# Kernel optimization log

Measured on AMD Instinct MI355X. Metric: run time of the kernel, lower is better.

Reference implementation:

```python
import math
import jax, jax.numpy as jnp
from jax import lax

D_MODEL = 1024
BATCH = 2
SEQ = 8192
DEPTH = 1
DEC_BATCH = 16
DEC_SEQ = 32
PAST_LEN = 2048

CHUNK = 64
EPS = 1e-6
DN_HEADS = 8
DN_DK = 128
DN_DV = 128
DN_QK = DN_HEADS * DN_DK
DN_V = DN_HEADS * DN_DV
DN_CONV_CH = 2 * DN_QK + DN_V
CONV_W = 4
MLA_HEADS = 8
QK_NOPE = 128
QK_ROPE = 64
QK_HEAD = QK_NOPE + QK_ROPE
V_HEAD = 128
KV_RANK = 512
MLA_Q = MLA_HEADS * QK_HEAD
MLA_V = MLA_HEADS * V_HEAD
ROPE_THETA = 10000.0
Q_BLOCK = 128
IN_WIDTHS = (DN_CONV_CH, DN_V, DN_HEADS, DN_HEADS, MLA_Q, KV_RANK, QK_ROPE, MLA_V, D_MODEL, D_MODEL)
IN_WIDTH = DN_CONV_CH + DN_V + 2 * DN_HEADS + MLA_Q + KV_RANK + QK_ROPE + MLA_V + 2 * D_MODEL


def _rms(x, gain):
    xf = x.astype(jnp.float32)
    y = xf * lax.rsqrt(jnp.mean(xf * xf, axis=-1, keepdims=True) + EPS)
    return (y * gain.astype(jnp.float32)).astype(x.dtype)


def _l2norm(x):
    return x * lax.rsqrt(jnp.sum(x * x, axis=-1, keepdims=True) + EPS)


def _rope(x, pos):
    half = QK_ROPE // 2
    inv = ROPE_THETA ** (-jnp.arange(half, dtype=jnp.float32) / half)
    ang = pos.astype(jnp.float32)[:, None] * inv
    ang = ang.reshape(ang.shape[0], *([1] * (x.ndim - 3)), half)
    cos, sin = jnp.cos(ang), jnp.sin(ang)
    xf = x.astype(jnp.float32)
    x1, x2 = xf[..., :half], xf[..., half:]
    return jnp.concatenate([x1 * cos - x2 * sin, x2 * cos + x1 * sin], axis=-1).astype(x.dtype)


def _split_in(proj):
    idx, s = [], 0
    for w in IN_WIDTHS[:-1]:
        s += w
        idx.append(s)
    return jnp.split(proj, idx, axis=-1)


def _short_conv(u, buf, w_conv):
    full = jnp.concatenate([buf, u], axis=1)
    T = u.shape[1]
    out = full[:, 0:T] * w_conv[0]
    for i in range(1, CONV_W):
        out = out + full[:, i:i + T] * w_conv[i]
    return jax.nn.silu(out), full[:, -(CONV_W - 1):]


def _gated_delta(q, k, v, g, beta, s0):
    B, T, H, _ = q.shape
    C = min(CHUNK, T)
    N = T // C
    qc, kc, vc = [jnp.moveaxis(a.reshape(B, N, C, H, a.shape[-1]), 3, 2) for a in (q, k, v)]
    gc, bc = [jnp.moveaxis(a.reshape(B, N, C, H), 3, 2) for a in (g, beta)]
    gcum = jnp.cumsum(gc, axis=-1)
    tri_incl = jnp.tril(jnp.ones((C, C), bool))
    tri_strict = jnp.tril(jnp.ones((C, C), bool), -1)
    decay = jnp.exp(jnp.where(tri_incl, gcum[..., :, None] - gcum[..., None, :], -jnp.inf))
    kb = kc * bc[..., None]
    L = jnp.where(tri_strict, jnp.einsum('bnhid,bnhjd->bnhij', kb, kc) * decay, 0.0)
    eye = jnp.eye(C, dtype=q.dtype)
    tinv = lax.linalg.triangular_solve(eye + L, jnp.broadcast_to(eye, L.shape), left_side=True, lower=True)
    eg = jnp.exp(gcum)
    w = tinv @ (kb * eg[..., None])
    u = tinv @ (vc * bc[..., None])
    attn = jnp.einsum('bnhid,bnhjd->bnhij', qc, kc) * decay
    qg = qc * eg[..., None]
    kd = kc * jnp.exp(gcum[..., -1:] - gcum)[..., None]
    glast = jnp.exp(gcum[..., -1])

    def step(S, xs):
        w_, u_, qg_, attn_, kd_, gl_ = xs
        vnew = u_ - w_ @ S
        o = qg_ @ S + attn_ @ vnew
        S = S * gl_[..., None, None] + jnp.swapaxes(kd_, -1, -2) @ vnew
        return S, o

    xs = tuple(jnp.moveaxis(a, 1, 0) for a in (w, u, qg, attn, kd, glast))
    S, o = lax.scan(step, s0, xs)
    o = jnp.moveaxis(jnp.moveaxis(o, 0, 1), 2, 3).reshape(B, T, H, v.shape[-1])
    return o, S


def _deltanet(qkv_raw, beta_raw, alpha_raw, conv_buf, s0, p):
    qkv, conv_new = _short_conv(qkv_raw, conv_buf, p['w_conv'])
    B, T, _ = qkv.shape
    f32 = jnp.float32
    q, k, v = jnp.split(qkv.astype(f32), [DN_QK, 2 * DN_QK], axis=-1)
    q = _l2norm(q.reshape(B, T, DN_HEADS, DN_DK)) * (DN_DK ** -0.5)
    k = _l2norm(k.reshape(B, T, DN_HEADS, DN_DK))
    v = v.reshape(B, T, DN_HEADS, DN_DV)
    beta = jax.nn.sigmoid(beta_raw.astype(f32))
    g = -jnp.exp(p['a_log'].astype(f32)) * jax.nn.softplus(alpha_raw.astype(f32) + p['dt_bias'].astype(f32))
    o, S = _gated_delta(q, k, v, g, beta, s0.astype(f32))
    o = _rms(o, p['dn_out_norm'])
    return o.reshape(B, T, DN_V).astype(qkv_raw.dtype), conv_new, S.astype(qkv_raw.dtype)


def _attend(qn, qr, qpos, kn, kr, v, kpos):
    s = jnp.einsum('bqhd,bkhd->bhqk', qn, kn) + jnp.einsum('bqhd,bkd->bhqk', qr, kr)
    s = s.astype(jnp.float32) * (QK_HEAD ** -0.5)
    mask = (kpos[None, :] // CHUNK) <= (qpos[:, None] // CHUNK)
    s = jnp.where(mask, s, -jnp.inf)
    pr = jax.nn.softmax(s, axis=-1).astype(v.dtype)
    return jnp.einsum('bhqk,bkhd->bqhd', pr, v)


def _mla(q_raw, ckv_raw, kr_raw, pos, past_ckv, past_kr, p):
    B, T, _ = q_raw.shape
    q = q_raw.reshape(B, T, MLA_HEADS, QK_HEAD)
    q_nope = _rms(q[..., :QK_NOPE], p['q_nope_norm'])
    q_rope = _rope(_rms(q[..., QK_NOPE:], p['q_rope_norm']), pos)
    ckv_new = _rms(ckv_raw, p['kv_norm'])
    kr_new = _rope(_rms(kr_raw, p['k_rope_norm']), pos)
    if past_ckv is None:
        ckv_all, kr_all, kpos = ckv_new, kr_new, pos
    else:
        ckv_all = jnp.concatenate([past_ckv, ckv_new], axis=1)
        kr_all = jnp.concatenate([past_kr, kr_new], axis=1)
        kpos = jnp.concatenate([jnp.arange(past_ckv.shape[1]), pos])
    Tk = ckv_all.shape[1]
    k_nope = _rms((ckv_all @ p['w_uk']).reshape(B, Tk, MLA_HEADS, QK_NOPE), p['k_nope_norm'])
    v = (ckv_all @ p['w_uv']).reshape(B, Tk, MLA_HEADS, V_HEAD)
    qb = Q_BLOCK if T % Q_BLOCK == 0 else T
    nb = T // qb
    qn_b = jnp.moveaxis(q_nope.reshape(B, nb, qb, MLA_HEADS, QK_NOPE), 1, 0)
    qr_b = jnp.moveaxis(q_rope.reshape(B, nb, qb, MLA_HEADS, QK_ROPE), 1, 0)
    qp_b = pos.reshape(nb, qb)
    o = lax.map(lambda a: _attend(a[0], a[1], a[2], k_nope, kr_all, v, kpos), (qn_b, qr_b, qp_b))
    o = jnp.moveaxis(o, 0, 1).reshape(B, T, MLA_V)
    return o, ckv_new, kr_new


def _layer(x, c, pos, conv_buf, s0, past_ckv, past_kr, p):
    B = x.shape[0]
    mod = c @ p['w_ada'] + p['b_ada']
    shift, scale, gate = jnp.split(mod, 3, axis=-1)
    h = _rms(x, p['norm_gain']) * (1 + scale[:, None, :]) + shift[:, None, :]
    (qkv_raw, z_a, beta_raw, alpha_raw, q_raw, ckv_raw, kr_raw, z_b, g_a, g_b) = _split_in(h @ p['w_in'])
    if conv_buf is None:
        conv_buf = jnp.zeros((B, CONV_W - 1, DN_CONV_CH), x.dtype)
    if s0 is None:
        s0 = jnp.zeros((B, DN_HEADS, DN_DK, DN_DV), jnp.float32)
    o_a, conv_new, s_new = _deltanet(qkv_raw, beta_raw, alpha_raw, conv_buf, s0, p)
    o_b, ckv_new, kr_new = _mla(q_raw, ckv_raw, kr_raw, pos, past_ckv, past_kr, p)
    u_a = o_a * jax.nn.silu(z_a)
    u_b = o_b * jax.nn.silu(z_b)
    merged = jax.nn.sigmoid(g_a) * (u_a @ p['w_o_dn']) + jax.nn.sigmoid(g_b) * (u_b @ p['w_o_mla'])
    y = x + gate[:, None, :] * (merged @ p['w_out'])
    return y, conv_new, s_new, ckv_new, kr_new


def setup_inputs(seed: int = 0) -> dict:
    key = jax.random.key(seed)
    ks = jax.random.split(key, 32)
    f32 = jnp.float32

    def nrm(k, shape, scale):
        return jax.random.normal(k, shape, f32) * scale

    def gain(k, n):
        return 1.0 + 0.05 * jax.random.normal(k, (DEPTH, n), f32)

    dt = jnp.exp(jax.random.uniform(ks[12], (DEPTH, DN_HEADS), f32, math.log(1e-3), math.log(1e-1)))
    return {
        'x_prompt': nrm(ks[0], (BATCH, SEQ, D_MODEL), 1.0),
        'x_sample': nrm(ks[1], (DEC_BATCH, DEC_SEQ, D_MODEL), 1.0),
        'c_prompt': nrm(ks[2], (BATCH, D_MODEL), 1.0),
        'c_sample': nrm(ks[3], (DEC_BATCH, D_MODEL), 1.0),
        'cache_ckv': nrm(ks[4], (DEPTH, DEC_BATCH, PAST_LEN, KV_RANK), 1.0),
        'cache_krope': nrm(ks[5], (DEPTH, DEC_BATCH, PAST_LEN, QK_ROPE), 1.0),
        'state_delta': nrm(ks[6], (DEPTH, DEC_BATCH, DN_HEADS, DN_DK, DN_DV), 0.1),
        'state_conv': nrm(ks[7], (DEPTH, DEC_BATCH, CONV_W - 1, DN_CONV_CH), 1.0),
        'norm_gain': gain(ks[8], D_MODEL),
        'w_ada': nrm(ks[9], (DEPTH, D_MODEL, 3 * D_MODEL), 0.5 * D_MODEL ** -0.5),
        'b_ada': nrm(ks[10], (DEPTH, 3 * D_MODEL), 0.01),
        'w_in': nrm(ks[11], (DEPTH, D_MODEL, IN_WIDTH), D_MODEL ** -0.5),
        'w_conv': nrm(ks[13], (DEPTH, CONV_W, DN_CONV_CH), CONV_W ** -0.5),
        'a_log': jnp.log(jax.random.uniform(ks[14], (DEPTH, DN_HEADS), f32, 1.0, 16.0)),
        'dt_bias': dt + jnp.log(-jnp.expm1(-dt)),
        'dn_out_norm': gain(ks[15], DN_DV),
        'q_nope_norm': gain(ks[16], QK_NOPE),
        'q_rope_norm': gain(ks[17], QK_ROPE),
        'k_nope_norm': gain(ks[18], QK_NOPE),
        'k_rope_norm': gain(ks[19], QK_ROPE),
        'kv_norm': gain(ks[20], KV_RANK),
        'w_uk': nrm(ks[21], (DEPTH, KV_RANK, MLA_HEADS * QK_NOPE), KV_RANK ** -0.5),
        'w_uv': nrm(ks[22], (DEPTH, KV_RANK, MLA_V), KV_RANK ** -0.5),
        'w_o_dn': nrm(ks[23], (DEPTH, DN_V, D_MODEL), DN_V ** -0.5),
        'w_o_mla': nrm(ks[24], (DEPTH, MLA_V, D_MODEL), MLA_V ** -0.5),
        'w_out': nrm(ks[25], (DEPTH, D_MODEL, D_MODEL), D_MODEL ** -0.5),
    }


def reference(x_prompt, x_sample, c_prompt, c_sample, cache_ckv, cache_krope, state_delta, state_conv,
              norm_gain, w_ada, b_ada, w_in, w_conv, a_log, dt_bias, dn_out_norm,
              q_nope_norm, q_rope_norm, k_nope_norm, k_rope_norm, kv_norm,
              w_uk, w_uv, w_o_dn, w_o_mla, w_out):
    pos_p = jnp.arange(x_prompt.shape[1])
    pos_s = cache_ckv.shape[2] + jnp.arange(x_sample.shape[1])
    yp, ys = x_prompt, x_sample
    ckv_p, kr_p, sd_p, cv_p = [], [], [], []
    ckv_s, kr_s, sd_s, cv_s = [], [], [], []
    for l in range(DEPTH):
        p = dict(norm_gain=norm_gain[l], w_ada=w_ada[l], b_ada=b_ada[l], w_in=w_in[l], w_conv=w_conv[l],
                 a_log=a_log[l], dt_bias=dt_bias[l], dn_out_norm=dn_out_norm[l],
                 q_nope_norm=q_nope_norm[l], q_rope_norm=q_rope_norm[l], k_nope_norm=k_nope_norm[l],
                 k_rope_norm=k_rope_norm[l], kv_norm=kv_norm[l], w_uk=w_uk[l], w_uv=w_uv[l],
                 w_o_dn=w_o_dn[l], w_o_mla=w_o_mla[l], w_out=w_out[l])
        yp, cvp, sdp, kvp, krp = _layer(yp, c_prompt, pos_p, None, None, None, None, p)
        ys, cvs, sds, kvs, krs = _layer(ys, c_sample, pos_s, state_conv[l], state_delta[l],
                                        cache_ckv[l], cache_krope[l], p)
        ckv_p.append(kvp); kr_p.append(krp); sd_p.append(sdp); cv_p.append(cvp)
        ckv_s.append(kvs); kr_s.append(krs); sd_s.append(sds); cv_s.append(cvs)
    new_ckv_p, new_kr_p = jnp.stack(ckv_p), jnp.stack(kr_p)
# ... rest of the reference not shown
```

## Files before the change

### kernel.hip

```cpp
#include <hip/hip_runtime.h>
#include <hip/hip_cooperative_groups.h>
#include <cstdio>
#include <cstdint>
namespace cg = cooperative_groups;
namespace pg8 {
#define PG8_LAS __attribute__((address_space(3)))
typedef unsigned short bf16_t;
typedef short bf16x8 __attribute__((ext_vector_type(8)));
typedef float f32x4 __attribute__((ext_vector_type(4)));
typedef unsigned u32x4 __attribute__((ext_vector_type(4)));
constexpr int BM = 256, BK = 64, HALF = 128, HTB = HALF * BK * 2  , STAGE_BYTES = 8 * HTB, NXCD = 8, WGM = 8;

__host__ __device__ __forceinline__ int lds_byte(int r, int c) { const int st = (r >> 4) * 2 + (c >> 5), rr = r & 15, cc = c & 31, ob = rr * 64 + cc * 2; return st * 1024 + (ob ^ (((ob >> 9) & 1) << 5)); }
__host__ __device__ __forceinline__ void stage_rc(int b, int& R, int& C) { const int st = b / 1024, sb = b % 1024, swz = sb ^ (((sb >> 9) & 1) << 5); R = (st >> 1) * 16 + swz / 64; C = (st & 1) * 32 + (swz % 64) / 2; }
__host__ __device__ __forceinline__ int perm32(int rho) { const int n = rho >> 4, i = rho & 15; return 8 * (i >> 2) + 4 * n + (i & 3); }

struct Unit { int pm, pn; };
struct Gemm { const bf16_t* A; const bf16_t* As; const bf16_t* A2; const bf16_t* A2s; const bf16_t* Bt; int M, N, K, lda, ldb, pm_split, nt1; };

struct StaticOrder {
    int nM, nN, nwg, G, c;
    __host__ __device__ void init(int M, int N, int G_, int c_) { nM = M / BM; nN = N / BM; nwg = nM * nN; G = G_; c = c_; }
    __host__ __device__ bool next(int i, Unit& u) const {
        const long L = (long)i * G + c; if (L >= nwg) return false;
// ... 394 lines not shown
    for (int row = gw; row < nrows; row += NGW) { bf16_t* k = KN + (size_t)row * 1024 + lane * 16; float f[16]; unpack8(*(const u32x4*)k, f); unpack8(*(const u32x4*)(k + 8), f + 8);
        float ss = 0.f;
#pragma unroll
        for (int e = 0; e < 16; ++e) ss += f[e] * f[e];
        ss += __shfl_xor(ss, 1); ss += __shfl_xor(ss, 2); ss += __shfl_xor(ss, 4);
        const float rn = rsqrtf(ss * (1.f / 128.f) + EPS);
#pragma unroll
        for (int e = 0; e < 16; ++e) f[e] *= rn * p.in[I_KNN][(lane & 7) * 16 + e];
        *(u32x4*)k = pack8(f); *(u32x4*)(k + 8) = pack8(f + 8); }
}
__device__ __forceinline__ void build_sample_kv(const Params& p, int wid, int lane) {
    const int gw = blockIdx.x * 8 + wid, NGW = gridDim.x * 8;
    bf16_t* CA = (bf16_t*)(p.ws + W_CKVALL); bf16_t* KA = (bf16_t*)(p.ws + W_KRALL);
    for (int R = gw; R < MKS; R += NGW) { const int b = R / TKS, t = R - b * TKS;
        if (t < 2048) { const float* s = p.in[I_CCKV] + ((size_t)b * 2048 + t) * 512 + lane * 8; const f32x4 a = *(const f32x4*)s, c = *(const f32x4*)(s + 4);
            u32x4 w; w.x = pk2(a.x, a.y); w.y = pk2(a.z, a.w); w.z = pk2(c.x, c.y); w.w = pk2(c.z, c.w); *(u32x4*)(CA + (size_t)R * 512 + lane * 8) = w;
            KA[(size_t)R * 64 + lane] = f2bf(p.in[I_CKR][((size_t)b * 2048 + t) * 64 + lane]); }
        else { const int lr = b * 32 + t - 2048; *(u32x4*)(CA + (size_t)R * 512 + lane * 8) = *(const u32x4*)((const bf16_t*)(p.ws + W_CKVS) + (size_t)lr * 512 + lane * 8);
            KA[(size_t)R * 64 + lane] = ((const bf16_t*)(p.ws + W_KRS))[(size_t)lr * 64 + lane]; } }
}
#define MFMA32(a, b, c) __builtin_amdgcn_mfma_f32_32x32x16_bf16((a), (b), (c), 0, 0, 0)
#define MFMA16(a, b, c) __builtin_amdgcn_mfma_f32_16x16x32_bf16((a), (b), (c), 0, 0, 0)
constexpr int AT_KR = 17408, AT_KB = 26624, AT_BUF = 45056;
template <bool SAMPLE>
__device__ __forceinline__ void attn_unit(LAS unsigned char* lds, const bf16_t* Q, int ldq, const bf16_t* KN, int ldkn, const bf16_t* KR, const bf16_t* VT, int ldvt,
                                          int ntiles, int limit, bool active, bf16_t* UB, int tid, int lane) {
    const int r = lane & 31, hh = lane >> 5;
    bf16x8 qf[12];
#pragma unroll
    for (int s = 0; s < 12; ++s) qf[s] = active ? *(const bf16x8*)(Q + (size_t)r * ldq + 16 * s + 8 * hh) : (bf16x8){0, 0, 0, 0, 0, 0, 0, 0};
    f32x16 o[4];
#pragma unroll
    for (int d = 0; d < 4; ++d)
#pragma unroll
        for (int e = 0; e < 16; ++e) o[d][e] = 0.f;
    float m_run = -__builtin_inff(), l_run = 0.f;
    const int wv = __builtin_amdgcn_readfirstlane(tid >> 6);
    unsigned aoff[6];
#pragma unroll
    for (int i_ = 0; i_ < 6; ++i_) { const int ch_ = wv + 8 * i_; unsigned o_ = 0;
        if (ch_ < 17) { const int sg_ = ch_ * 64 + lane, row_ = sg_ / 17; int c_ = sg_ - row_ * 17; c_ = c_ > 15 ? 15 : c_; o_ = (unsigned)(row_ * ldkn + c_ * 8) * 2u; }
        else if (ch_ < 26) { const int sg_ = (ch_ - 17) * 64 + lane, row_ = sg_ / 9; int c_ = sg_ - row_ * 9; c_ = c_ > 7 ? 7 : c_; o_ = (unsigned)(row_ * 64 + c_ * 8) * 2u; }
        else if (ch_ < 44) { const int sg_ = (ch_ - 26) * 64 + lane, row_ = sg_ / 9; int c_ = sg_ - row_ * 9; c_ = c_ > 7 ? 7 : c_; o_ = (unsigned)(row_ * ldvt + c_ * 8) * 2u; }
        aoff[i_] = o_; }
#define AT_ISSUE(j, buf) do { LAS unsigned char* b_ = lds + (buf) * AT_BUF; const char* kn_ = (const char*)KN + (size_t)(j) * 128 * ldkn; const char* kr_ = (const char*)KR + (size_t)(j) * 8192; const char* vt_ = (const char*)VT + (size_t)(j) * 128; \
        _Pragma("unroll") for (int i_ = 0; i_ < 6; ++i_) { const int ch_ = wv + 8 * i_; unsigned o_ = aoff[i_]; asm volatile("" : "+v"(o_)); \
        if (ch_ < 17) __builtin_amdgcn_global_load_lds((const unsigned*)(kn_ + o_), (LAS unsigned*)(b_ + ch_ * 1024), 16, 0, 0); \
// ... 26 lines not shown
#pragma unroll
            for (int e = 0; e < 16; ++e) { s0[e] = __builtin_amdgcn_exp2f(s0[e] - mn); s1[e] = __builtin_amdgcn_exp2f(s1[e] - mn); ps += s0[e] + s1[e]; }
            l_run = l_run * alpha + ps;
#pragma unroll
            for (int d = 0; d < 4; ++d)
#pragma unroll
                for (int e = 0; e < 16; ++e) o[d][e] *= alpha;
            bf16x8 pf[4];
#pragma unroll
            for (int sp = 0; sp < 4; ++sp) { const int hf = sp & 1; u32x4 w;
                if (sp < 2) { w.x = pk2(s0[8 * hf + 0], s0[8 * hf + 1]); w.y = pk2(s0[8 * hf + 2], s0[8 * hf + 3]); w.z = pk2(s0[8 * hf + 4], s0[8 * hf + 5]); w.w = pk2(s0[8 * hf + 6], s0[8 * hf + 7]); }
                else        { w.x = pk2(s1[8 * hf + 0], s1[8 * hf + 1]); w.y = pk2(s1[8 * hf + 2], s1[8 * hf + 3]); w.z = pk2(s1[8 * hf + 4], s1[8 * hf + 5]); w.w = pk2(s1[8 * hf + 6], s1[8 * hf + 7]); }
                pf[sp] = __builtin_bit_cast(bf16x8, w); }
#pragma unroll
            for (int d = 0; d < 4; ++d) { __builtin_amdgcn_sched_barrier(0);
#pragma unroll
                for (int sp = 0; sp < 4; ++sp) { const LAS unsigned char* va = vb + (32 * d + r) * 144 + (16 * sp + 4 * hh) * 2;
                    const u32x2 lo = *(const LAS u32x2*)va, hi = *(const LAS u32x2*)(va + 16); const u32x4 w = {lo.x, lo.y, hi.x, hi.y};
                    o[d] = MFMA32(__builtin_bit_cast(bf16x8, w), pf[sp], o[d]); } }
        }
        __syncthreads();
    }
#undef AT_ISSUE
    if (active) {
        const float lt = l_run + __shfl_xor(l_run, 32), inv = 1.f / lt;
        int r2 = r, h2 = hh; asm volatile("" : "+v"(r2), "+v"(h2));
        char* ub = (char*)UB;
#pragma unroll
        for (int d = 0; d < 4; ++d)
#pragma unroll
            for (int g4 = 0; g4 < 4; ++g4) { bf16_t* up = (bf16_t*)(ub + (unsigned)(r2 * 1024 + 32 * d + 8 * g4 + 4 * h2) * 2u); const u32x2 z = *(const u32x2*)up;
                const float z0 = bflo(z.x), z1 = bfhi(z.x), z2 = bflo(z.y), z3 = bfhi(z.y);
                u32x2 w; w.x = pk2(o[d][4 * g4 + 0] * inv * siluf_(z0), o[d][4 * g4 + 1] * inv * siluf_(z1)); w.y = pk2(o[d][4 * g4 + 2] * inv * siluf_(z2), o[d][4 * g4 + 3] * inv * siluf_(z3));
                *(u32x2*)up = w; }
    }
}
__device__ __forceinline__ void attn_prompt_phase(const Params& p, LAS unsigned char* lds, int tid, int wid, int lane) {
    const int G = gridDim.x, bx = blockIdx.x; const int vcu = (G % 8 == 0) ? (bx % 8) * (G / 8) + bx / 8 : bx;
    for (int item = vcu; item < 512; item += G) {
        const int pr = item & 255, bh = pr >> 4, pi = pr & 15, qb = item < 256 ? 31 - pi : pi, b = bh >> 3, h = bh & 7;
        const size_t tok0 = (size_t)b * 8192; const int q0 = qb * 256 + wid * 32;
        attn_unit<false>(lds, (const bf16_t*)(p.ws + W_QP) + (tok0 + q0) * 1536 + h * 192, 1536, (const bf16_t*)(p.ws + W_KN) + tok0 * 1024 + h * 128, 1024,
                         (const bf16_t*)(p.ws + W_KRP) + tok0 * 64, (const bf16_t*)(p.ws + W_VT) + (size_t)(h * 128) * MP + tok0, MP,
                         4 * qb + 4, 4 * qb + (wid >> 1), true, (bf16_t*)(p.ws + W_UBP) + (tok0 + q0) * 1024 + h * 128, tid, lane);
    }
}
__device__ __forceinline__ void attn_sample_phase(const Params& p, LAS unsigned char* lds, int tid, int wid, int lane) {
    const int G = gridDim.x, bx = blockIdx.x; const int vcu = (G % 8 == 0) ? (bx % 8) * (G / 8) + bx / 8 : bx;
    for (int item = vcu; item < 128; item += G) { const int b = item >> 3, h = item & 7; const size_t tok0 = (size_t)b * TKS;
        attn_unit<true>(lds, (const bf16_t*)(p.ws + W_QS) + (size_t)(b * 32) * 1536 + h * 192, 1536, (const bf16_t*)(p.ws + W_KNS) + tok0 * 1024 + h * 128, 1024,
                        (const bf16_t*)(p.ws + W_KRALL) + tok0 * 64, (const bf16_t*)(p.ws + W_VTS) + (size_t)(h * 128) * MKS + tok0, MKS,
                        33, 33, wid == 0, (bf16_t*)(p.ws + W_UBS) + (size_t)(b * 32) * 1024 + h * 128, tid, lane);
    }
}
constexpr int PR_KH = 0, PR_QH = 17408, PR_KT = 34816, PR_KT0 = 53248, PR_VT0 = 71680, PR_LM = 90112, PR_TB = 107520, PR_TBE = 116736, PR_AT = 125952, PR_VEC = 134144, PR_TL = 135168;
__device__ __forceinline__ void prep_conv(const Params& p, float (&acc)[16], int part, bool smp, bool valid, int b, int h, int n, int row, int cg, size_t grow0) {
    const bf16_t* QKV = (const bf16_t*)(p.ws + W_QKV); const bf16_t* HALO = (const bf16_t*)(p.ws + W_HALO);
    const int col0 = part * 1024 + h * 128 + cg * 16;
#pragma unroll
    for (int e = 0; e < 16; ++e) acc[e] = 0.f;
#pragma unroll 1
    for (int i = 0; i < 4; ++i) { const int tt = row - 3 + i; float x[16];
#pragma unroll
        for (int e = 0; e < 16; ++e) x[e] = 0.f;
        if (valid) {
            if (tt >= 0 || (!smp && n > 0)) { const bf16_t* s = tt >= 0 ? QKV + (grow0 + tt) * 3072 + col0 : HALO + (((size_t)(b * 128 + n - 1)) * 3 + (tt + 3)) * 3072 + col0;
                unpack8(*(const u32x4*)s, x); unpack8(*(const u32x4*)(s + 8), x + 8); }
            else if (smp) { const float* s = p.in[I_SC] + ((size_t)b * 3 + (tt + 3)) * 3072 + col0;
#pragma unroll
                for (int e = 0; e < 4; ++e) { const f32x4 v = *(const f32x4*)(s + 4 * e); x[4 * e] = v.x; x[4 * e + 1] = v.y; x[4 * e + 2] = v.z; x[4 * e + 3] = v.w; } }
        }
        const float* wc = p.in[I_WCONV] + (size_t)i * 3072 + col0;
#pragma unroll
        for (int e = 0; e < 4; ++e) { const f32x4 w = *(const f32x4*)(wc + 4 * e); acc[4 * e] += x[4 * e] * w.x; acc[4 * e + 1] += x[4 * e + 1] * w.y; acc[4 * e + 2] += x[4 * e + 2] * w.z; acc[4 * e + 3] += x[4 * e + 3] * w.w; }
        if (i == 3) {
            float* o = nullptr;
            if (!smp && n == 127 && row >= 61) o = p.out + O_CVP + ((size_t)b * 3 + (row - 61)) * 3072 + col0;
            if (smp && row >= 29 && row < 32) o = p.out + O_CVS + ((size_t)b * 3 + (row - 29)) * 3072 + col0;
            if (o) {
#pragma unroll
                for (int e = 0; e < 4; ++e) *(f32x4*)(o + 4 * e) = (f32x4){x[4 * e], x[4 * e + 1], x[4 * e + 2], x[4 * e + 3]}; }
        }
    }
#pragma unroll
    for (int e = 0; e < 16; ++e) acc[e] = siluf_(acc[e]);
}
__device__ __forceinline__ void prep_unit(const Params& p, LAS unsigned char* lds, int u, int tid, int wid, int lane) {
    const bool smp = u >= 2048; int b, h, n;
    if (!smp) { b = u >> 10; h = (u >> 7) & 7; n = u & 127; } else { b = (u - 2048) >> 3; h = (u - 2048) & 7; n = 0; }
    const int row = tid >> 3, cg = tid & 7; const bool valid = !smp || row < 32;
    const size_t grow0 = smp ? (size_t)MP + b * 32 : (size_t)b * 8192 + n * 64;
    bf16_t* QKV = (bf16_t*)(p.ws + W_QKV);
    LAS float* gv = (LAS float*)(lds + PR_VEC); LAS float* betav = gv + 64; LAS float* gcv = gv + 128;
    if (wid == 0) { float g = 0.f, bt = 0.f;
        if (!smp || lane < 32) { const float* ba = (const float*)(p.ws + W_BA) + (grow0 + lane) * 16; bt = sigmoidf_(ba[h]); const float xx = ba[8 + h] + p.in[I_DTB][h];
            const float sp = xx > 20.f ? xx : log1pf(__expf(xx)); g = -__expf(p.in[I_ALOG][h]) * sp; }
        betav[lane] = bt; float c = g;
#pragma unroll
        for (int o = 1; o < 64; o <<= 1) { const float t = __shfl_up(c, o); if (lane >= o) c += t; }
        gcv[lane] = c; }
    __syncthreads();
    const float gc = gcv[row], eg = __expf(gc), ed = __expf(gcv[63] - gc);
    bf16_t* dq; if (!smp) dq = QKV + (grow0 + row) * 3072 + h * 128 + cg * 16; else dq = (bf16_t*)(p.ws + W_SQKV) + (size_t)(u - 2048) * 3 * 8192 + row * 128 + cg * 16;
    const size_t pstep = smp ? 8192 : 1024;
    LAS bf16_t* KH = (LAS bf16_t*)(lds + PR_KH); LAS bf16_t* QH = (LAS bf16_t*)(lds + PR_QH); LAS bf16_t* KT = (LAS bf16_t*)(lds + PR_KT); LAS bf16_t* KT0 = (LAS bf16_t*)(lds + PR_KT0); LAS bf16_t* VT0 = (LAS bf16_t*)(lds + PR_VT0);
    {   float a[16]; prep_conv(p, a, 0, smp, valid, b, h, n, row, cg, grow0);
        float sq = 0.f;
#pragma unroll
        for (int e = 0; e < 16; ++e) sq += a[e] * a[e];
        sq += __shfl_xor(sq, 1); sq += __shfl_xor(sq, 2); sq += __shfl_xor(sq, 4);
        const float rq = rsqrtf(sq + EPS) * 0.08838834764831845f;
#pragma unroll
        for (int e = 0; e < 16; ++e) a[e] *= rq;
        __syncthreads();
        *(LAS u32x4*)(QH + row * 136 + cg * 16) = pack8(a); *(LAS u32x4*)(QH + row * 136 + cg * 16 + 8) = pack8(a + 8);
#pragma unroll
        for (int e = 0; e < 16; ++e) a[e] *= eg;
        *(u32x4*)dq = pack8(a); *(u32x4*)(dq + 8) = pack8(a + 8); }
    {   float a[16]; prep_conv(p, a, 1, smp, valid, b, h, n, row, cg, grow0);
        float sk = 0.f;
#pragma unroll
        for (int e = 0; e < 16; ++e) sk += a[e] * a[e];
        sk += __shfl_xor(sk, 1); sk += __shfl_xor(sk, 2); sk += __shfl_xor(sk, 4);
        const float rk = rsqrtf(sk + EPS);
#pragma unroll
        for (int e = 0; e < 16; ++e) a[e] *= rk;
        __syncthreads();
        *(LAS u32x4*)(KH + row * 136 + cg * 16) = pack8(a); *(LAS u32x4*)(KH + row * 136 + cg * 16 + 8) = pack8(a + 8);
#pragma unroll
        for (int e = 0; e < 16; ++e) { KT[(cg * 16 + e) * 72 + row] = f2bf(a[e] * ed); KT0[(cg * 16 + e) * 72 + row] = f2bf(a[e]); } }
    {   float a[16]; prep_conv(p, a, 2, smp, valid, b, h, n, row, cg, grow0);
        __syncthreads();
#pragma unroll
        for (int e = 0; e < 16; ++e) VT0[(cg * 16 + e) * 72 + row] = f2bf(a[e]); }
    __syncthreads();
    {
        const LAS unsigned char* KHb = lds + PR_KH; const LAS unsigned char* QHb = lds + PR_QH; const int c = lane & 15, g = lane >> 4, mi = wid >> 1;
        f32x4 kk[2], qk[2];
#pragma unroll
        for (int j = 0; j < 2; ++j) { kk[j] = (f32x4){0.f, 0.f, 0.f, 0.f}; qk[j] = kk[j]; }
#pragma unroll
        for (int s = 0; s < 4; ++s) { const bf16x8 aK = *(const LAS bf16x8*)(KHb + (16 * mi + c) * 272 + (32 * s + 8 * g) * 2), aQ = *(const LAS bf16x8*)(QHb + (16 * mi + c) * 272 + (32 * s + 8 * g) * 2);
#pragma unroll
            for (int j = 0; j < 2; ++j) { const int nj = 2 * (wid & 1) + j; const bf16x8 bK = *(const LAS bf16x8*)(KHb + (16 * nj + c) * 272 + (32 * s + 8 * g) * 2);
                kk[j] = MFMA16(aK, bK, kk[j]); qk[j] = MFMA16(aQ, bK, qk[j]); } }
        LAS float* LM = (LAS float*)(lds + PR_LM); LAS bf16_t* ATs = (LAS bf16_t*)(lds + PR_AT);
#pragma unroll
        for (int j = 0; j < 2; ++j) { const int cj = 16 * (2 * (wid & 1) + j) + c; const float gj = gcv[cj];
#pragma unroll
            for (int e = 0; e < 4; ++e) { const int ri = 16 * mi + 4 * g + e; const float dec = (cj <= ri) ? __expf(gcv[ri] - gj) : 0.f;
                LM[ri * 68 + cj] = (cj < ri) ? betav[ri] * kk[j][e] * dec : 0.f; ATs[ri * 64 + cj] = f2bf(qk[j][e] * dec); } }
    }
    __syncthreads();
    if (wid == 0) {
        const LAS float* LM = (const LAS float*)(lds + PR_LM); LAS float* TL = (LAS float*)(lds + PR_TL); LAS bf16_t* TBs = (LAS bf16_t*)(lds + PR_TB); LAS bf16_t* TBe = (LAS bf16_t*)(lds + PR_TBE); const float bc = betav[lane], bce = bc * __expf(gcv[lane]);
        for (int i = 0; i < 64; ++i) { float a0 = (i == lane) ? 1.f : 0.f, a1 = 0.f, a2 = 0.f, a3 = 0.f; int j = 0;
            for (; j + 4 <= i; j += 4) { const f32x4 l4 = *(const LAS f32x4*)(LM + i * 68 + j);
                a0 -= l4.x * TL[j * 64 + lane]; a1 -= l4.y * TL[(j + 1) * 64 + lane]; a2 -= l4.z * TL[(j + 2) * 64 + lane]; a3 -= l4.w * TL[(j + 3) * 64 + lane]; }
            for (; j < i; ++j) a0 -= LM[i * 68 + j] * TL[j * 64 + lane];
            const float a = (a0 + a1) + (a2 + a3); TL[i * 64 + lane] = a; TBs[i * 72 + lane] = f2bf(a * bc); TBe[i * 72 + lane] = f2bf(a * bce); }
    }
    __syncthreads();
    {
        const int c = lane & 15, g = lane >> 4;
        f32x4 aw[4], au[4];
#pragma unroll
        for (int mb = 0; mb < 4; ++mb) { aw[mb] = (f32x4){0.f, 0.f, 0.f, 0.f}; au[mb] = aw[mb]; }
#pragma unroll
        for (int s = 0; s < 2; ++s) { const bf16x8 bk = *(const LAS bf16x8*)(lds + PR_KT0 + (16 * wid + c) * 144 + (32 * s + 8 * g) * 2), bv = *(const LAS bf16x8*)(lds + PR_VT0 + (16 * wid + c) * 144 + (32 * s + 8 * g) * 2);
#pragma unroll
            for (int mb = 0; mb < 4; ++mb) { aw[mb] = MFMA16(*(const LAS bf16x8*)(lds + PR_TBE + (16 * mb + c) * 144 + (32 * s + 8 * g) * 2), bk, aw[mb]);
                au[mb] = MFMA16(*(const LAS bf16x8*)(lds + PR_TB + (16 * mb + c) * 144 + (32 * s + 8 * g) * 2), bv, au[mb]); } }
        char* wb = smp ? (char*)((bf16_t*)(p.ws + W_SQKV) + (size_t)(u - 2048) * 3 * 8192 + 8192 + 16 * wid) : (char*)(QKV + grow0 * 3072 + 1024 + h * 128 + 16 * wid);
        const unsigned rs = smp ? 128u : 3072u, us = smp ? 8192u * 2u : 1024u * 2u;
#pragma unroll
        for (int mb = 0; mb < 4; ++mb)
#pragma unroll
            for (int e = 0; e < 4; ++e) { const unsigned off = ((unsigned)(16 * mb + 4 * g + e) * rs + (unsigned)c) * 2u; *(bf16_t*)(wb + off) = f2bf(aw[mb][e]); *(bf16_t*)(wb + us + off) = f2bf(au[mb][e]); }
    }
    {   bf16_t* KDT = (bf16_t*)(p.ws + W_KDT) + (size_t)u * 8192; bf16_t* ATG = (bf16_t*)(p.ws + W_TB) + (size_t)u * 4096;
#pragma unroll
        for (int i = 0; i < 2; ++i) { const int pc = tid + 512 * i, r = pc >> 3, c = pc & 7; *(u32x4*)(KDT + r * 64 + c * 8) = *(const LAS u32x4*)(lds + PR_KT + r * 144 + c * 16); }
        { const int r = tid >> 3, c = tid & 7; *(u32x4*)(ATG + r * 64 + c * 8) = *(const LAS u32x4*)(lds + PR_AT + r * 128 + c * 16); }
        if (tid == 0) ((float*)(p.ws + W_GL))[u] = __expf(gcv[63]);
    }
    __syncthreads();
}
constexpr int SC_QG = 0, SC_W = 17408, SC_KD = 34816, SC_AT = 53248, SC_U = 62464, SC_Z = 78848, SC_WV = 95232, SC_WVB = 6656, SC_EX = 148480;
constexpr int NSEG = 8, SEGLEN = 16;
template <int mode>
__device__ __forceinline__ void scan_chain(const Params& p, LAS unsigned char* lds, int bh, int seg, int tid, int wid, int lane) {
    constexpr bool smp = mode == 3, emit = mode >= 2; const int b = bh >> 3, h = bh & 7; const int nsteps = smp ? 1 : SEGLEN;
    asm volatile("" : "+v"(tid), "+v"(lane));
    const int c = lane & 15, g = lane >> 4;
    LAS unsigned char* ST = lds + SC_WV + wid * SC_WVB; LAS unsigned char* RT = ST + 4352; LAS float* EX = (LAS float*)(lds + SC_EX);
    float* MB = (float*)(p.ws + W_MB);
    f32x4 S[8];
#pragma unroll
    for (int mb = 0; mb < 8; ++mb) S[mb] = (f32x4){0.f, 0.f, 0.f, 0.f};
    if (smp) { const char* sd = (const char*)(p.in[I_SD] + ((size_t)bh * 128) * 128 + 16 * wid);
#pragma unroll
        for (int mb = 0; mb < 8; ++mb)
#pragma unroll
// ... 213 lines not shown
__global__ void __launch_bounds__(512, 2) hybrid_fwd(Params p_arg) {
    extern __shared__ __attribute__((aligned(16))) unsigned char lds_raw[];
    LAS unsigned char* lds = (LAS unsigned char*)lds_raw;
    cg::grid_group grid = cg::this_grid();
    volatile LAS unsigned* MISC = (volatile LAS unsigned*)(lds + LDS_BYTES - 64);
    if (threadIdx.x < 8) MISC[threadIdx.x] = 0u;
    __syncthreads();
    XcdBarrier xbar = xcd_barrier_post((unsigned*)p_arg.ws, MISC);
#define PH(k) if (PH_LO <= (k) && (k) < PH_HI)
#if defined(__HIP_DEVICE_COMPILE__)
#define LOADP() Params p; { const __attribute__((address_space(4))) Params* kp_ = (const __attribute__((address_space(4))) Params*)__builtin_amdgcn_kernarg_segment_ptr(); asm volatile("" : "+s"(kp_)); p = *(const Params*)kp_; } unsigned char* ws = p.ws; (void)ws; int tid = threadIdx.x; asm volatile("" : "+v"(tid)); const int lane = tid & 63, wid = __builtin_amdgcn_readfirstlane(tid >> 6); (void)lane; (void)wid
#else
#define LOADP() Params p = p_arg; unsigned char* ws = p.ws; (void)ws; int tid = threadIdx.x; const int lane = tid & 63, wid = tid >> 6; (void)lane; (void)wid
#endif
#define SYNC(k) if (PH_LO <= (k) && (k) + 1 < PH_HI) { if ((k) == 0) grid.sync(); else xcd_barrier(xbar); }
#ifdef XSYNC
    for (int i_ = 0; i_ < XSYNC; ++i_) xcd_barrier(xbar);
#endif
    PH(0) { LOADP(); for (int rep_ = 0; rep_ < REPP; ++rep_) p0_phase(p, lds, tid, wid, lane); } SYNC(0);
    PH(1) { LOADP(); for (int rep_ = 0; rep_ < REPP; ++rep_) p1_phase(p, wid, lane); } SYNC(1);
    PH(2) { LOADP();
        pg8::Gemm g = mk_gemm((const bf16_t*)(p.out + O_CKVP), (const bf16_t*)(p.out + O_CKVS), 64, (const bf16_t*)(ws + W_BT_DN), MT, 4352, 1024, 1024, 1024);
        EpiProj E{0, ws, p.out}; run_gemm(lds, g, E); } SYNC(2);
    PH(3) { LOADP(); for (int u = blockIdx.x; u < 2176; u += gridDim.x) prep_unit(p, lds, u, tid, wid, lane); } SYNC(3);
    PH(4) { LOADP();
        for (int rep_ = 0; rep_ < REPS1; ++rep_) for (int ci = blockIdx.x; ci < 256; ci += gridDim.x) { if (ci & 1) scan_chain<1>(p, lds, ci >> 4, (ci >> 1) & 7, tid, wid, lane); else scan_chain<0>(p, lds, ci >> 4, (ci >> 1) & 7, tid, wid, lane); }
        xcd_barrier(xbar); }
    PH(4) { LOADP();
        for (int ci = blockIdx.x; ci < 256; ci += gridDim.x) { if (ci < 128) scan_chain<2>(p, lds, ci >> 3, ci & 7, tid, wid, lane); else scan_chain<3>(p, lds, ci - 128, 0, tid, wid, lane); } } SYNC(4);
    PH(5) { LOADP();
        pg8::Gemm g = mk_gemm((const bf16_t*)(p.out + O_CKVP), (const bf16_t*)(p.out + O_CKVS), 64, (const bf16_t*)(ws + W_BT_MLA), MT, 5376, 1024, 1024, 1024);
        EpiProj E{1, ws, p.out}; run_gemm(lds, g, E); } SYNC(5);
    PH(6) { LOADP(); e1_phase(p, wid, lane); } SYNC(6);
    PH(7) { LOADP();
        { pg8::Gemm g = mk_gemm((const bf16_t*)(ws + W_CKVP), nullptr, 1 << 20, (const bf16_t*)(ws + W_BT_UKV), MP, 1024, 512, 512, 512); EpiStore E{(bf16_t*)(ws + W_KN), 1024}; run_gemm(lds, g, E); }
        { pg8::Gemm g = mk_gemm((const bf16_t*)(ws + W_BT_UKV) + (size_t)1024 * 512, nullptr, 1 << 20, (const bf16_t*)(ws + W_CKVP), 1024, MP, 512, 512, 512); EpiStore E{(bf16_t*)(ws + W_VT), MP}; run_gemm(lds, g, E); } } SYNC(7);
    PH(8) { LOADP(); e2_phase(p, (bf16_t*)(ws + W_KN), MP, wid, lane); } SYNC(8);
    PH(9) { LOADP(); attn_prompt_phase(p, lds, tid, wid, lane); } SYNC(9);
    PH(10) { LOADP();
        pg8::Gemm g = mk_gemm((const bf16_t*)(ws + W_UAP), nullptr, 1 << 20, (const bf16_t*)(ws + W_BT_O), MP, 1024, 2048, 1024, 2048); g.A2 = (const bf16_t*)(ws + W_UBP); g.A2s = g.A2; g.nt1 = 16;
        EpiMerge E{(const bf16_t*)(p.out + O_YP), (bf16_t*)(ws + W_MRGP)}; run_gemm(lds, g, E);
        build_sample_kv(p, wid, lane); } SYNC(10);
    PH(11) { LOADP();
        { pg8::Gemm g = mk_gemm((const bf16_t*)(ws + W_MRGP), nullptr, 1 << 20, (const bf16_t*)(ws + W_BT_OUT), MP, 1024, 1024, 1024, 1024);
          EpiOut E{p.in[I_XP], p.out + O_YP, (const float*)(ws + W_MOD), 8192, 0}; run_gemm(lds, g, E); }
        { pg8::Gemm g = mk_gemm((const bf16_t*)(ws + W_CKVALL), nullptr, 1 << 20, (const bf16_t*)(ws + W_BT_UKV), MKS, 1024, 512, 512, 512); EpiStore E{(bf16_t*)(ws + W_KNS), 1024}; run_gemm(lds, g, E); }
        { pg8::Gemm g = mk_gemm((const bf16_t*)(ws + W_BT_UKV) + (size_t)1024 * 512, nullptr, 1 << 20, (const bf16_t*)(ws + W_CKVALL), 1024, MKS, 512, 512, 512); EpiStore E{(bf16_t*)(ws + W_VTS), MKS}; run_gemm(lds, g, E); } } SYNC(11);
    PH(12) { LOADP(); e2_phase(p, (bf16_t*)(ws + W_KNS), MKS, wid, lane); } SYNC(12);
    PH(13) { LOADP(); attn_sample_phase(p, lds, tid, wid, lane); } SYNC(13);
    PH(14) { LOADP(); pg8::Gemm g = mk_gemm((const bf16_t*)(ws + W_UAS), nullptr, 1 << 20, (const bf16_t*)(ws + W_BT_O), MS, 1024, 2048, 1024, 2048); g.A2 = (const bf16_t*)(ws + W_UBS); g.A2s = g.A2; g.nt1 = 16;
        EpiMerge E{(const bf16_t*)(p.out + O_YS), (bf16_t*)(ws + W_MRGS)}; run_gemm(lds, g, E); } SYNC(14);
    PH(15) { LOADP(); pg8::Gemm g = mk_gemm((const bf16_t*)(ws + W_MRGS), nullptr, 1 << 20, (const bf16_t*)(ws + W_BT_OUT), MS, 1024, 1024, 1024, 1024);
        EpiOut E{p.in[I_XS], p.out + O_YS, (const float*)(ws + W_MOD), 32, 2}; run_gemm(lds, g, E); }
}

extern "C" void kernel_launch(void* const* d_in, const int* in_sizes, int n_in, void* d_out, int out_size, void* d_ws, size_t ws_size, hipStream_t stream) {
    static int grid = 0;
    if (grid == 0) {
        int dev = 0, cus = 0, per_cu = 0;
        if (n_in != 26 || ws_size < 256 * MiB) { fprintf(stderr, "kernel_launch: unexpected n_in %d / ws %zu\n", n_in, ws_size); grid = -1; return; }
        hipGetDevice(&dev); hipDeviceGetAttribute(&cus, hipDeviceAttributeMultiprocessorCount, dev);
// ... 15 lines not shown
```

Measured before the change: 2.286 ms.

## Prefetch conv inputs up front and block-parallelize the chunk triangular inverse

The prep phase now issues all causal-conv input loads (q/k/v rows, halo, sample state) into registers before the barrier instead of loading per part inside prep_conv. It also drops several intermediate __syncthreads. The 64x64 lower-triangular solve, previously done serially by one wave, becomes a blocked 16x16 forward substitution whose off-diagonal blocks are computed by all threads. DRY template variants gated by XPREP/XATTN macros are added for timing experiments but are off by default. The register prefetch raises VGPR pressure and adds extra barriers in the blocked solve.

```diff
diff --git a/kernel.hip b/kernel.hip
--- a/kernel.hip
+++ b/kernel.hip
@@ -440,7 +440,7 @@
 #define MFMA32(a, b, c) __builtin_amdgcn_mfma_f32_32x32x16_bf16((a), (b), (c), 0, 0, 0)
 #define MFMA16(a, b, c) __builtin_amdgcn_mfma_f32_16x16x32_bf16((a), (b), (c), 0, 0, 0)
 constexpr int AT_KR = 17408, AT_KB = 26624, AT_BUF = 45056;
-template <bool SAMPLE>
+template <bool SAMPLE, bool DRY = false>
 __device__ __forceinline__ void attn_unit(LAS unsigned char* lds, const bf16_t* Q, int ldq, const bf16_t* KN, int ldkn, const bf16_t* KR, const bf16_t* VT, int ldvt,
                                           int ntiles, int limit, bool active, bf16_t* UB, int tid, int lane) {
     const int r = lane & 31, hh = lane >> 5;
@@ -513,7 +513,7 @@
         __syncthreads();
     }
 #undef AT_ISSUE
-    if (active) {
+    if (active && !(DRY && l_run >= 0.f)) {
         const float lt = l_run + __shfl_xor(l_run, 32), inv = 1.f / lt;
         int r2 = r, h2 = hh; asm volatile("" : "+v"(r2), "+v"(h2));
         char* ub = (char*)UB;
@@ -526,12 +526,13 @@
                 *(u32x2*)up = w; }
     }
 }
+template <bool DRY>
 __device__ __forceinline__ void attn_prompt_phase(const Params& p, LAS unsigned char* lds, int tid, int wid, int lane) {
     const int G = gridDim.x, bx = blockIdx.x; const int vcu = (G % 8 == 0) ? (bx % 8) * (G / 8) + bx / 8 : bx;
     for (int item = vcu; item < 512; item += G) {
         const int pr = item & 255, bh = pr >> 4, pi = pr & 15, qb = item < 256 ? 31 - pi : pi, b = bh >> 3, h = bh & 7;
         const size_t tok0 = (size_t)b * 8192; const int q0 = qb * 256 + wid * 32;
-        attn_unit<false>(lds, (const bf16_t*)(p.ws + W_QP) + (tok0 + q0) * 1536 + h * 192, 1536, (const bf16_t*)(p.ws + W_KN) + tok0 * 1024 + h * 128, 1024,
+        attn_unit<false, DRY>(lds, (const bf16_t*)(p.ws + W_QP) + (tok0 + q0) * 1536 + h * 192, 1536, (const bf16_t*)(p.ws + W_KN) + tok0 * 1024 + h * 128, 1024,
                          (const bf16_t*)(p.ws + W_KRP) + tok0 * 64, (const bf16_t*)(p.ws + W_VT) + (size_t)(h * 128) * MP + tok0, MP,
                          4 * qb + 4, 4 * qb + (wid >> 1), true, (bf16_t*)(p.ws + W_UBP) + (tok0 + q0) * 1024 + h * 128, tid, lane);
     }
@@ -545,43 +546,39 @@
     }
 }
 constexpr int PR_KH = 0, PR_QH = 17408, PR_KT = 34816, PR_KT0 = 53248, PR_VT0 = 71680, PR_LM = 90112, PR_TB = 107520, PR_TBE = 116736, PR_AT = 125952, PR_VEC = 134144, PR_TL = 135168;
-__device__ __forceinline__ void prep_conv(const Params& p, float (&acc)[16], int part, bool smp, bool valid, int b, int h, int n, int row, int cg, size_t grow0) {
-    const bf16_t* QKV = (const bf16_t*)(p.ws + W_QKV); const bf16_t* HALO = (const bf16_t*)(p.ws + W_HALO);
-    const int col0 = part * 1024 + h * 128 + cg * 16;
+constexpr int PR_XT = 151552;
+__device__ __forceinline__ void prep_conv(const Params& p, float (&acc)[16], const u32x4 (&raw)[4][2], int col0) {
 #pragma unroll
     for (int e = 0; e < 16; ++e) acc[e] = 0.f;
-#pragma unroll 1
-    for (int i = 0; i < 4; ++i) { const int tt = row - 3 + i; float x[16];
-#pragma unroll
-        for (int e = 0; e < 16; ++e) x[e] = 0.f;
-        if (valid) {
-            if (tt >= 0 || (!smp && n > 0)) { const bf16_t* s = tt >= 0 ? QKV + (grow0 + tt) * 3072 + col0 : HALO + (((size_t)(b * 128 + n - 1)) * 3 + (tt + 3)) * 3072 + col0;
-                unpack8(*(const u32x4*)s, x); unpack8(*(const u32x4*)(s + 8), x + 8); }
-            else if (smp) { const float* s = p.in[I_SC] + ((size_t)b * 3 + (tt + 3)) * 3072 + col0;
-#pragma unroll
-                for (int e = 0; e < 4; ++e) { const f32x4 v = *(const f32x4*)(s + 4 * e); x[4 * e] = v.x; x[4 * e + 1] = v.y; x[4 * e + 2] = v.z; x[4 * e + 3] = v.w; } }
-        }
+#pragma unroll
+    for (int i = 0; i < 4; ++i) { float x[16]; unpack8(raw[i][0], x); unpack8(raw[i][1], x + 8);
         const float* wc = p.in[I_WCONV] + (size_t)i * 3072 + col0;
 #pragma unroll
-        for (int e = 0; e < 4; ++e) { const f32x4 w = *(const f32x4*)(wc + 4 * e); acc[4 * e] += x[4 * e] * w.x; acc[4 * e + 1] += x[4 * e + 1] * w.y; acc[4 * e + 2] += x[4 * e + 2] * w.z; acc[4 * e + 3] += x[4 * e + 3] * w.w; }
-        if (i == 3) {
-            float* o = nullptr;
-            if (!smp && n == 127 && row >= 61) o = p.out + O_CVP + ((size_t)b * 3 + (row - 61)) * 3072 + col0;
-            if (smp && row >= 29 && row < 32) o = p.out + O_CVS + ((size_t)b * 3 + (row - 29)) * 3072 + col0;
-            if (o) {
-#pragma unroll
-                for (int e = 0; e < 4; ++e) *(f32x4*)(o + 4 * e) = (f32x4){x[4 * e], x[4 * e + 1], x[4 * e + 2], x[4 * e + 3]}; }
-        }
-    }
+        for (int e = 0; e < 4; ++e) { const f32x4 w = *(const f32x4*)(wc + 4 * e); acc[4 * e] += x[4 * e] * w.x; acc[4 * e + 1] += x[4 * e + 1] * w.y; acc[4 * e + 2] += x[4 * e + 2] * w.z; acc[4 * e + 3] += x[4 * e + 3] * w.w; } }
 #pragma unroll
     for (int e = 0; e < 16; ++e) acc[e] = siluf_(acc[e]);
 }
-__device__ __forceinline__ void prep_unit(const Params& p, LAS unsigned char* lds, int u, int tid, int wid, int lane) {
+template <bool DRY>
+__device__ __forceinline__ void prep_unit(const Params& p, LAS unsigned char* lds, int u, int tid0, int wid, int lane0) {
     const bool smp = u >= 2048; int b, h, n;
     if (!smp) { b = u >> 10; h = (u >> 7) & 7; n = u & 127; } else { b = (u - 2048) >> 3; h = (u - 2048) & 7; n = 0; }
-    const int row = tid >> 3, cg = tid & 7; const bool valid = !smp || row < 32;
     const size_t grow0 = smp ? (size_t)MP + b * 32 : (size_t)b * 8192 + n * 64;
-    bf16_t* QKV = (bf16_t*)(p.ws + W_QKV);
+    bf16_t* QKV = (bf16_t*)(p.ws + W_QKV); const bf16_t* HALO = (const bf16_t*)(p.ws + W_HALO);
+    int tid = tid0, lane = lane0; asm volatile("" : "+v"(tid), "+v"(lane));
+    int row = tid >> 3, cg = tid & 7; const bool valid = !smp || row < 32;
+    u32x4 raw[3][4][2];
+#define PREP_STAGE(P0_, P1_) _Pragma("unroll") for (int part = P0_; part < P1_; ++part) { \
+        const char* qb_ = (const char*)(QKV + grow0 * 3072 + part * 1024 + h * 128); const char* hb_ = (const char*)(HALO + ((size_t)(b * 128 + n - 1) * 3) * 3072 + part * 1024 + h * 128); \
+        const char* sb_ = (const char*)(p.in[I_SC] + ((size_t)b * 3) * 3072 + part * 1024 + h * 128); \
+        _Pragma("unroll") for (int i = 0; i < 4; ++i) { const int tt = row - 3 + i; raw[part][i][0] = (u32x4){0u, 0u, 0u, 0u}; raw[part][i][1] = raw[part][i][0]; \
+            if (valid) { \
+                if (tt >= 0) { const unsigned off_ = (unsigned)(tt * 3072 + cg * 16) * 2u; raw[part][i][0] = *(const u32x4*)(qb_ + off_); raw[part][i][1] = *(const u32x4*)(qb_ + off_ + 16); } \
+                else if (!smp && n > 0) { const unsigned off_ = (unsigned)((tt + 3) * 3072 + cg * 16) * 2u; raw[part][i][0] = *(const u32x4*)(hb_ + off_); raw[part][i][1] = *(const u32x4*)(hb_ + off_ + 16); } \
+                else if (smp) { const unsigned off_ = (unsigned)((tt + 3) * 3072 + cg * 16) * 4u; float x[16]; \
+                    _Pragma("unroll") for (int e = 0; e < 4; ++e) { const f32x4 v = *(const f32x4*)(sb_ + off_ + 16 * e); x[4 * e] = v.x; x[4 * e + 1] = v.y; x[4 * e + 2] = v.z; x[4 * e + 3] = v.w; } \
+                    raw[part][i][0] = pack8(x); raw[part][i][1] = pack8(x + 8); } \
+            } } }
+    PREP_STAGE(0, 2)
     LAS float* gv = (LAS float*)(lds + PR_VEC); LAS float* betav = gv + 64; LAS float* gcv = gv + 128;
     if (wid == 0) { float g = 0.f, bt = 0.f;
         if (!smp || lane < 32) { const float* ba = (const float*)(p.ws + W_BA) + (grow0 + lane) * 16; bt = sigmoidf_(ba[h]); const float xx = ba[8 + h] + p.in[I_DTB][h];
@@ -590,12 +587,24 @@
 #pragma unroll
         for (int o = 1; o < 64; o <<= 1) { const float t = __shfl_up(c, o); if (lane >= o) c += t; }
         gcv[lane] = c; }
+    asm volatile("s_waitcnt vmcnt(0)" ::: "memory");
     __syncthreads();
+    PREP_STAGE(2, 3)
+#undef PREP_STAGE
+    __builtin_amdgcn_sched_barrier(0);
+    asm volatile("" : "+v"(row), "+v"(cg));
+    if (!DRY) { float* o = nullptr;
+        if (!smp && n == 127 && row >= 61) o = p.out + O_CVP + ((size_t)b * 3 + (row - 61)) * 3072;
+        if (smp && row >= 29 && row < 32) o = p.out + O_CVS + ((size_t)b * 3 + (row - 29)) * 3072;
+        if (o) {
+#pragma unroll
+            for (int part = 0; part < 3; ++part) { float x[16]; unpack8(raw[part][3][0], x); unpack8(raw[part][3][1], x + 8); float* op = o + part * 1024 + h * 128 + cg * 16;
+#pragma unroll
+                for (int e = 0; e < 4; ++e) *(f32x4*)(op + 4 * e) = (f32x4){x[4 * e], x[4 * e + 1], x[4 * e + 2], x[4 * e + 3]}; } } }
     const float gc = gcv[row], eg = __expf(gc), ed = __expf(gcv[63] - gc);
-    bf16_t* dq; if (!smp) dq = QKV + (grow0 + row) * 3072 + h * 128 + cg * 16; else dq = (bf16_t*)(p.ws + W_SQKV) + (size_t)(u - 2048) * 3 * 8192 + row * 128 + cg * 16;
-    const size_t pstep = smp ? 8192 : 1024;
+    bf16_t* dq; if (!smp) dq = (bf16_t*)((char*)(QKV + grow0 * 3072 + h * 128) + (unsigned)(row * 3072 + cg * 16) * 2u); else dq = (bf16_t*)((char*)((bf16_t*)(p.ws + W_SQKV) + (size_t)(u - 2048) * 3 * 8192) + (unsigned)(row * 128 + cg * 16) * 2u);
     LAS bf16_t* KH = (LAS bf16_t*)(lds + PR_KH); LAS bf16_t* QH = (LAS bf16_t*)(lds + PR_QH); LAS bf16_t* KT = (LAS bf16_t*)(lds + PR_KT); LAS bf16_t* KT0 = (LAS bf16_t*)(lds + PR_KT0); LAS bf16_t* VT0 = (LAS bf16_t*)(lds + PR_VT0);
-    {   float a[16]; prep_conv(p, a, 0, smp, valid, b, h, n, row, cg, grow0);
+    {   float a[16]; prep_conv(p, a, raw[0], h * 128 + cg * 16);
         float sq = 0.f;
 #pragma unroll
         for (int e = 0; e < 16; ++e) sq += a[e] * a[e];
@@ -603,12 +612,12 @@
         const float rq = rsqrtf(sq + EPS) * 0.08838834764831845f;
 #pragma unroll
         for (int e = 0; e < 16; ++e) a[e] *= rq;
-        __syncthreads();
         *(LAS u32x4*)(QH + row * 136 + cg * 16) = pack8(a); *(LAS u32x4*)(QH + row * 136 + cg * 16 + 8) = pack8(a + 8);
 #pragma unroll
         for (int e = 0; e < 16; ++e) a[e] *= eg;
-        *(u32x4*)dq = pack8(a); *(u32x4*)(dq + 8) = pack8(a + 8); }
-    {   float a[16]; prep_conv(p, a, 1, smp, valid, b, h, n, row, cg, grow0);
+        if (!DRY) { *(u32x4*)dq = pack8(a); *(u32x4*)(dq + 8) = pack8(a + 8); } }
+    __builtin_amdgcn_sched_barrier(0);
+    {   float a[16]; prep_conv(p, a, raw[1], 1024 + h * 128 + cg * 16);
         float sk = 0.f;
 #pragma unroll
         for (int e = 0; e < 16; ++e) sk += a[e] * a[e];
@@ -616,15 +625,15 @@
         const float rk = rsqrtf(sk + EPS);
 #pragma unroll
         for (int e = 0; e < 16; ++e) a[e] *= rk;
-        __syncthreads();
         *(LAS u32x4*)(KH + row * 136 + cg * 16) = pack8(a); *(LAS u32x4*)(KH + row * 136 + cg * 16 + 8) = pack8(a + 8);
 #pragma unroll
         for (int e = 0; e < 16; ++e) { KT[(cg * 16 + e) * 72 + row] = f2bf(a[e] * ed); KT0[(cg * 16 + e) * 72 + row] = f2bf(a[e]); } }
-    {   float a[16]; prep_conv(p, a, 2, smp, valid, b, h, n, row, cg, grow0);
-        __syncthreads();
+    __builtin_amdgcn_sched_barrier(0);
+    {   float a[16]; prep_conv(p, a, raw[2], 2048 + h * 128 + cg * 16);
 #pragma unroll
         for (int e = 0; e < 16; ++e) VT0[(cg * 16 + e) * 72 + row] = f2bf(a[e]); }
     __syncthreads();
+    asm volatile("" : "+v"(tid), "+v"(lane));
     {
         const LAS unsigned char* KHb = lds + PR_KH; const LAS unsigned char* QHb = lds + PR_QH; const int c = lane & 15, g = lane >> 4, mi = wid >> 1;
         f32x4 kk[2], qk[2];
@@ -643,15 +652,36 @@
                 LM[ri * 68 + cj] = (cj < ri) ? betav[ri] * kk[j][e] * dec : 0.f; ATs[ri * 64 + cj] = f2bf(qk[j][e] * dec); } }
     }
     __syncthreads();
-    if (wid == 0) {
-        const LAS float* LM = (const LAS float*)(lds + PR_LM); LAS float* TL = (LAS float*)(lds + PR_TL); LAS bf16_t* TBs = (LAS bf16_t*)(lds + PR_TB); LAS bf16_t* TBe = (LAS bf16_t*)(lds + PR_TBE); const float bc = betav[lane], bce = bc * __expf(gcv[lane]);
-        for (int i = 0; i < 64; ++i) { float a0 = (i == lane) ? 1.f : 0.f, a1 = 0.f, a2 = 0.f, a3 = 0.f; int j = 0;
-            for (; j + 4 <= i; j += 4) { const f32x4 l4 = *(const LAS f32x4*)(LM + i * 68 + j);
-                a0 -= l4.x * TL[j * 64 + lane]; a1 -= l4.y * TL[(j + 1) * 64 + lane]; a2 -= l4.z * TL[(j + 2) * 64 + lane]; a3 -= l4.w * TL[(j + 3) * 64 + lane]; }
-            for (; j < i; ++j) a0 -= LM[i * 68 + j] * TL[j * 64 + lane];
-            const float a = (a0 + a1) + (a2 + a3); TL[i * 64 + lane] = a; TBs[i * 72 + lane] = f2bf(a * bc); TBe[i * 72 + lane] = f2bf(a * bce); }
+    asm volatile("" : "+v"(tid), "+v"(lane));
+    {
+        const LAS float* LM = (const LAS float*)(lds + PR_LM); LAS float* TL = (LAS float*)(lds + PR_TL); LAS float* XT = (LAS float*)(lds + PR_XT);
+        LAS bf16_t* TBs = (LAS bf16_t*)(lds + PR_TB); LAS bf16_t* TBe = (LAS bf16_t*)(lds + PR_TBE);
+#pragma unroll
+        for (int i = 0; i < 8; ++i) TL[tid + 512 * i] = 0.f;
+        __syncthreads();
+        if (wid == 0) { const int blk = lane >> 4, col = lane & 15; float x[16];
+#pragma unroll
+            for (int r = 0; r < 16; ++r) { float a = (r == col) ? 1.f : 0.f;
+#pragma unroll
+                for (int k = 0; k < r; ++k) a -= LM[(16 * blk + r) * 68 + 16 * blk + k] * x[k];
+                x[r] = a; TL[(16 * blk + r) * 64 + 16 * blk + col] = a; } }
+        __syncthreads();
+        for (int i = 1; i < 4; ++i) {
+            for (int e = tid; e < i * 256; e += 512) { const int j = e >> 8, r = (e >> 4) & 15, c = e & 15; float a = 0.f;
+                for (int kk = 16 * j; kk < 16 * i; ++kk) a += LM[(16 * i + r) * 68 + kk] * TL[kk * 64 + 16 * j + c];
+                XT[e] = a; }
+            __syncthreads();
+            for (int e = tid; e < i * 256; e += 512) { const int j = e >> 8, r = (e >> 4) & 15, c = e & 15; float a = 0.f;
+#pragma unroll
+                for (int k = 0; k < 16; ++k) a += TL[(16 * i + r) * 64 + 16 * i + k] * XT[(j << 8) + (k << 4) + c];
+                TL[(16 * i + r) * 64 + 16 * j + c] = -a; }
+            __syncthreads();
+        }
+#pragma unroll
+        for (int i = 0; i < 8; ++i) { const int e = tid + 512 * i, ri = e >> 6, cj = e & 63; const float t = TL[e] * betav[cj]; TBs[ri * 72 + cj] = f2bf(t); TBe[ri * 72 + cj] = f2bf(t * __expf(gcv[cj])); }
     }
     __syncthreads();
+    asm volatile("" : "+v"(tid), "+v"(lane));
     {
         const int c = lane & 15, g = lane >> 4;
         f32x4 aw[4], au[4];
@@ -667,9 +697,10 @@
 #pragma unroll
         for (int mb = 0; mb < 4; ++mb)
 #pragma unroll
-            for (int e = 0; e < 4; ++e) { const unsigned off = ((unsigned)(16 * mb + 4 * g + e) * rs + (unsigned)c) * 2u; *(bf16_t*)(wb + off) = f2bf(aw[mb][e]); *(bf16_t*)(wb + us + off) = f2bf(au[mb][e]); }
-    }
-    {   bf16_t* KDT = (bf16_t*)(p.ws + W_KDT) + (size_t)u * 8192; bf16_t* ATG = (bf16_t*)(p.ws + W_TB) + (size_t)u * 4096;
+            for (int e = 0; e < 4; ++e) { const unsigned off = ((unsigned)(16 * mb + 4 * g + e) * rs + (unsigned)c) * 2u; if (!DRY || aw[mb][e] == 123456.f) { *(bf16_t*)(wb + off) = f2bf(aw[mb][e]); *(bf16_t*)(wb + us + off) = f2bf(au[mb][e]); } }
+    }
+    asm volatile("" : "+v"(tid), "+v"(lane));
+    if (!DRY) {   bf16_t* KDT = (bf16_t*)(p.ws + W_KDT) + (size_t)u * 8192; bf16_t* ATG = (bf16_t*)(p.ws + W_TB) + (size_t)u * 4096;
 #pragma unroll
         for (int i = 0; i < 2; ++i) { const int pc = tid + 512 * i, r = pc >> 3, c = pc & 7; *(u32x4*)(KDT + r * 64 + c * 8) = *(const LAS u32x4*)(lds + PR_KT + r * 144 + c * 16); }
         { const int r = tid >> 3, c = tid & 7; *(u32x4*)(ATG + r * 64 + c * 8) = *(const LAS u32x4*)(lds + PR_AT + r * 128 + c * 16); }
@@ -929,7 +960,11 @@
     PH(2) { LOADP();
         pg8::Gemm g = mk_gemm((const bf16_t*)(p.out + O_CKVP), (const bf16_t*)(p.out + O_CKVS), 64, (const bf16_t*)(ws + W_BT_DN), MT, 4352, 1024, 1024, 1024);
         EpiProj E{0, ws, p.out}; run_gemm(lds, g, E); } SYNC(2);
-    PH(3) { LOADP(); for (int u = blockIdx.x; u < 2176; u += gridDim.x) prep_unit(p, lds, u, tid, wid, lane); } SYNC(3);
+    PH(3) { LOADP();
+#ifdef XPREP
+        for (int u = blockIdx.x; u < 2176; u += gridDim.x) prep_unit<true>(p, lds, u, tid, wid, lane);
+#endif
+        for (int u = blockIdx.x; u < 2176; u += gridDim.x) prep_unit<false>(p, lds, u, tid, wid, lane); } SYNC(3);
     PH(4) { LOADP();
         for (int rep_ = 0; rep_ < REPS1; ++rep_) for (int ci = blockIdx.x; ci < 256; ci += gridDim.x) { if (ci & 1) scan_chain<1>(p, lds, ci >> 4, (ci >> 1) & 7, tid, wid, lane); else scan_chain<0>(p, lds, ci >> 4, (ci >> 1) & 7, tid, wid, lane); }
         xcd_barrier(xbar); }
@@ -943,7 +978,11 @@
         { pg8::Gemm g = mk_gemm((const bf16_t*)(ws + W_CKVP), nullptr, 1 << 20, (const bf16_t*)(ws + W_BT_UKV), MP, 1024, 512, 512, 512); EpiStore E{(bf16_t*)(ws + W_KN), 1024}; run_gemm(lds, g, E); }
         { pg8::Gemm g = mk_gemm((const bf16_t*)(ws + W_BT_UKV) + (size_t)1024 * 512, nullptr, 1 << 20, (const bf16_t*)(ws + W_CKVP), 1024, MP, 512, 512, 512); EpiStore E{(bf16_t*)(ws + W_VT), MP}; run_gemm(lds, g, E); } } SYNC(7);
     PH(8) { LOADP(); e2_phase(p, (bf16_t*)(ws + W_KN), MP, wid, lane); } SYNC(8);
-    PH(9) { LOADP(); attn_prompt_phase(p, lds, tid, wid, lane); } SYNC(9);
+    PH(9) { LOADP();
+#ifdef XATTN
+        attn_prompt_phase<true>(p, lds, tid, wid, lane);
+#endif
+        attn_prompt_phase<false>(p, lds, tid, wid, lane); } SYNC(9);
     PH(10) { LOADP();
         pg8::Gemm g = mk_gemm((const bf16_t*)(ws + W_UAP), nullptr, 1 << 20, (const bf16_t*)(ws + W_BT_O), MP, 1024, 2048, 1024, 2048); g.A2 = (const bf16_t*)(ws + W_UBP); g.A2s = g.A2; g.nt1 = 16;
         EpiMerge E{(const bf16_t*)(p.out + O_YP), (bf16_t*)(ws + W_MRGP)}; run_gemm(lds, g, E);
```

Result: faster. 1.972 ms (-13.8%).
